# Performance work log

Hardware: AMD Instinct MI355X
Metric: run time of the kernel (lower is better)

## Reference

```python
"""Hybrid diffusion backbone (parallel head groups) over latent tokens with an un-noised context prefix.

Each of DEPTH layers:
  adaLN-modulated RMSNorm -> one combined input projection whose columns are partitioned into
    A: 2-D neighbourhood attention heads (8 x 128; 8x16 clamped grid window plus all context keys
       in one softmax; learned per-head 2-D relative position bias)
    B: Fourier mixing channel groups (4 x 128; real part of the 2-D DFT over positions x group channels)
    C: Hyena order-2 channels (512; centred width-3 short conv gates, two-sided implicit long filters
       applied through rfft / irfft with zero padding to 2L)
  -> per-group RMSNorm, concatenation over groups, one output projection, adaLN gate, residual add;
  adaLN-modulated RMSNorm -> gated MLP with a centred depthwise conv before the activation -> gate, residual.
Context tokens share all layer weights, are modulated by c_ctx and read only context tokens.

Inputs:  x (BATCH, SEQ, D_MODEL), c (BATCH, D_MODEL), ctx (BATCH, CTX_LEN, D_MODEL), c_ctx (D_MODEL,),
         per-layer weights stacked on a leading DEPTH axis.
Output:  (BATCH, SEQ, D_MODEL) latent stream after the final RMSNorm.
"""
import math
import jax
import jax.numpy as jnp
from jax import lax
import numpy as np

D_MODEL = 2048
BATCH = 2
SEQ = 16384
DEPTH = 4

GRID_W = 64
CTX_LEN = 256
D_MIX = D_MODEL
HEAD_DIM = 128
NA_WIDTH = D_MIX // 2
NA_HEADS = NA_WIDTH // HEAD_DIM
NA_KH = 8
NA_KW = 16
FN_WIDTH = D_MIX // 4
FN_GROUPS = 4
FN_GROUP_DIM = FN_WIDTH // FN_GROUPS
HY_WIDTH = D_MIX - NA_WIDTH - FN_WIDTH
HY_ORDER = 2
HY_BANDS = 16
HY_EMB = 1 + 2 * HY_BANDS
HY_FILTER_HIDDEN = 64
HY_FAST_DECAY = 0.3
HY_SLOW_DECAY = 1.5
HY_TARGET = 1e-2
HY_MIN_DECAY = math.log(HY_TARGET) / HY_SLOW_DECAY
HY_MAX_DECAY = math.log(HY_TARGET) / HY_FAST_DECAY
CONV_W = 3
D_FF = 11 * D_MODEL // 4
D_IN = 3 * NA_WIDTH + FN_WIDTH + (HY_ORDER + 1) * HY_WIDTH
N_MOD = 6
EPS = 1e-6


def rmsnorm(x, g):
    xf = x.astype(jnp.float32)
    y = xf * lax.rsqrt(jnp.mean(xf * xf, axis=-1, keepdims=True) + EPS)
    return (y * g.astype(jnp.float32)).astype(x.dtype)


def modulate(h, shift, scale):
    return h * (1 + scale) + shift


def dwconv_centred(x, w, b):
    L = x.shape[1]
    pad = CONV_W // 2
    xp = jnp.pad(x, ((0, 0), (pad, pad), (0, 0)))
    return sum(xp[:, j:j + L] * w[j] for j in range(CONV_W)) + b


def heads(t):
    return t.reshape(*t.shape[:-1], NA_HEADS, HEAD_DIM)


def split_projection(p):
    o1, o2, o3 = NA_WIDTH, 2 * NA_WIDTH, 3 * NA_WIDTH
    o4 = o3 + FN_WIDTH
    return p[..., :o1], p[..., o1:o2], p[..., o2:o3], p[..., o3:o4], p[..., o4:]


def neighbourhood_attention(q, k, v, kc, vc, rpb):
    B, L, H, Dh = q.shape
    rows = L // GRID_W
    kh = min(NA_KH, rows)
    n_loc = kh * NA_KW
    scale = Dh ** -0.5
    col = np.arange(GRID_W)
    col_start = np.clip(col - NA_KW // 2, 0, GRID_W - NA_KW)
    col_idx = col_start[:, None] + np.arange(NA_KW)[None, :]
    dcol = col_idx - col[:, None] + (NA_KW - 1)
    rpb_cols = rpb[:, :, dcol]
    kg = k.reshape(B, rows, GRID_W, H, Dh)
    vg = v.reshape(B, rows, GRID_W, H, Dh)
    q_rows = q.reshape(B, rows, GRID_W, H, Dh).transpose(1, 0, 2, 3, 4)

    def row_block(args):
        r, q_r = args
        r0 = jnp.clip(r - kh // 2, 0, rows - kh)
        k_rows = lax.dynamic_slice_in_dim(kg, r0, kh, axis=1)
        v_rows = lax.dynamic_slice_in_dim(vg, r0, kh, axis=1)
        k_win = jnp.take(k_rows, col_idx, axis=2)
        v_win = jnp.take(v_rows, col_idx, axis=2)
        drow = r0 + jnp.arange(kh) - r + (NA_KH - 1)
        bias = jnp.take(rpb_cols, drow, axis=1).transpose(0, 2, 1, 3)
        s_loc = jnp.einsum("bqhd,biqjhd->bhqij", q_r, k_win).astype(jnp.float32) * scale
        s_loc = s_loc + bias.astype(jnp.float32)
        s_ctx = jnp.einsum("bqhd,bchd->bhqc", q_r, kc).astype(jnp.float32) * scale
        s = jnp.concatenate([s_loc.reshape(B, H, GRID_W, n_loc), s_ctx], axis=-1)
        p = jax.nn.softmax(s, axis=-1).astype(v.dtype)
        p_loc = p[..., :n_loc].reshape(B, H, GRID_W, kh, NA_KW)
        return (jnp.einsum("bhqij,biqjhd->bqhd", p_loc, v_win)
                + jnp.einsum("bhqc,bchd->bqhd", p[..., n_loc:], vc))

    out = lax.map(row_block, (jnp.arange(rows), q_rows))
    return out.transpose(1, 0, 2, 3, 4).reshape(B, L, H * Dh)


def context_attention(qc, kc, vc):
    B, Lc, H, Dh = qc.shape
    s = jnp.einsum("bqhd,bkhd->bhqk", qc, kc).astype(jnp.float32) * (Dh ** -0.5)
    p = jax.nn.softmax(s, axis=-1).astype(vc.dtype)
    return jnp.einsum("bhqk,bkhd->bqhd", p, vc).reshape(B, Lc, H * Dh)


def fourier_mix(f):
    B, L, _ = f.shape
    fg = f.astype(jnp.float32).reshape(B, L, FN_GROUPS, FN_GROUP_DIM)
    y = jnp.fft.fft2(fg, axes=(1, 3), norm="ortho").real
    return y.reshape(B, L, FN_WIDTH).astype(f.dtype)


def hyena_kernel_spectrum(L, w1, b1, w2, b2, w3, freq):
    pos = jnp.arange(L, dtype=jnp.float32)[:, None]
    t = pos / max(L - 1, 1)
    bands = jnp.linspace(1e-4, HY_BANDS - 1, HY_BANDS, dtype=jnp.float32)
    ang = bands * (2.0 * math.pi / L) * pos
    z = jnp.concatenate([t, jnp.cos(ang), -jnp.sin(ang)], axis=-1)
    hdn = jnp.sin(freq * (z @ w1 + b1))
    hdn = jnp.sin(freq * (hdn @ w2 + b2))
    h = (hdn @ w3).astype(jnp.float32).reshape(L, HY_ORDER, 2, HY_WIDTH)
    deltas = jnp.linspace(HY_MIN_DECAY, HY_MAX_DECAY, HY_WIDTH, dtype=jnp.float32)
    h = h * jnp.exp(-t * jnp.abs(deltas))[:, None, None, :]
    hf, hb = h[:, :, 0], h[:, :, 1]
    kernel = jnp.concatenate([hf, jnp.zeros_like(hf[:1]), hb[:0:-1]], axis=0)
    return jnp.fft.rfft(kernel, axis=0)


def long_conv(z, k_spec, bias):
    L = z.shape[1]
    zf = z.astype(jnp.float32)
    y = jnp.fft.irfft(jnp.fft.rfft(zf, n=2 * L, axis=1) * k_spec, n=2 * L, axis=1)[:, :L]
    return (y + zf * bias).astype(z.dtype)


def hyena_mix(u, conv_w, conv_b, k_spec, bias):
    u = dwconv_centred(u, conv_w, conv_b)
    v, x1, x2 = jnp.split(u, HY_ORDER + 1, axis=-1)
    z = x1 * long_conv(v, k_spec[:, 0], bias[0])
    return x2 * long_conv(z, k_spec[:, 1], bias[1])


def merge_groups(a, f, hy, g):
    o1, o2 = NA_WIDTH, NA_WIDTH + FN_WIDTH
    return jnp.concatenate([rmsnorm(a, g[:o1]), rmsnorm(f, g[o1:o2]), rmsnorm(hy, g[o2:])], axis=-1)


def conv_gated_mlp(h, w_up, conv_w, conv_b, w_down):
    gate, up = jnp.split(h @ w_up, 2, axis=-1)
    return (jax.nn.gelu(dwconv_centred(gate, conv_w, conv_b), approximate=True) * up) @ w_down


def setup_inputs(seed: int = 0) -> dict:
    key = jax.random.key(seed)
    ks = jax.random.split(key, 26)

    def nrm(k, shape, s):
        return s * jax.random.normal(k, shape, dtype=jnp.float32)

    def gain(k, shape):
        return 1.0 + 0.02 * jax.random.normal(k, shape, dtype=jnp.float32)

    return {
        "x": nrm(ks[0], (BATCH, SEQ, D_MODEL), 1.0),
        "c": nrm(ks[1], (BATCH, D_MODEL), 1.0),
        "ctx": nrm(ks[2], (BATCH, CTX_LEN, D_MODEL), 1.0),
        "c_ctx": nrm(ks[3], (D_MODEL,), 1.0),
        "ada_w": nrm(ks[4], (DEPTH, D_MODEL, N_MOD * D_MODEL), 0.3 * D_MODEL ** -0.5),
        "ada_b": nrm(ks[5], (DEPTH, N_MOD * D_MODEL), 0.02),
        "norm1_g": gain(ks[6], (DEPTH, D_MODEL)),
        "norm2_g": gain(ks[7], (DEPTH, D_MODEL)),
        "w_in": nrm(ks[8], (DEPTH, D_MODEL, D_IN), D_MODEL ** -0.5),
        "na_rpb": nrm(ks[9], (DEPTH, NA_HEADS, 2 * NA_KH - 1, 2 * NA_KW - 1), 0.02),
        "hy_conv_w": nrm(ks[10], (DEPTH, CONV_W, (HY_ORDER + 1) * HY_WIDTH), CONV_W ** -0.5),
        "hy_conv_b": nrm(ks[11], (DEPTH, (HY_ORDER + 1) * HY_WIDTH), 0.02),
        "hy_w1": nrm(ks[12], (DEPTH, HY_EMB, HY_FILTER_HIDDEN), HY_EMB ** -0.5),
        "hy_b1": nrm(ks[13], (DEPTH, HY_FILTER_HIDDEN), 0.02),
        "hy_w2": nrm(ks[14], (DEPTH, HY_FILTER_HIDDEN, HY_FILTER_HIDDEN), HY_FILTER_HIDDEN ** -0.5),
        "hy_b2": nrm(ks[15], (DEPTH, HY_FILTER_HIDDEN), 0.02),
        "hy_w3": nrm(ks[16], (DEPTH, HY_FILTER_HIDDEN, HY_ORDER * 2 * HY_WIDTH), HY_FILTER_HIDDEN ** -0.5),
        "hy_freq": gain(ks[17], (DEPTH, HY_FILTER_HIDDEN)),
        "hy_bias": nrm(ks[18], (DEPTH, HY_ORDER, HY_WIDTH), 0.1),
        "mix_norm_g": gain(ks[19], (DEPTH, D_MIX)),
        "w_out": nrm(ks[20], (DEPTH, D_MIX, D_MODEL), D_MIX ** -0.5),
        "ffn_w_up": nrm(ks[21], (DEPTH, D_MODEL, 2 * D_FF), D_MODEL ** -0.5),
        "ffn_conv_w": nrm(ks[22], (DEPTH, CONV_W, D_FF), CONV_W ** -0.5),
        "ffn_conv_b": nrm(ks[23], (DEPTH, D_FF), 0.02),
        "ffn_w_down": nrm(ks[24], (DEPTH, D_FF, D_MODEL), D_FF ** -0.5),
        "final_norm_g": gain(ks[25], (D_MODEL,)),
    }


def reference(x, c, ctx, c_ctx, ada_w, ada_b, norm1_g, norm2_g, w_in, na_rpb,
              hy_conv_w, hy_conv_b, hy_w1, hy_b1, hy_w2, hy_b2, hy_w3, hy_freq, hy_bias,
              mix_norm_g, w_out, ffn_w_up, ffn_conv_w, ffn_conv_b, ffn_w_down, final_norm_g):
    L = x.shape[1]
    Lc = ctx.shape[1]
    xc = ctx
    s_lat = jax.nn.silu(c)
    s_ctx = jax.nn.silu(c_ctx)
    for l in range(DEPTH):
        update_ctx = l < DEPTH - 1
        mod = (s_lat @ ada_w[l] + ada_b[l])[:, None, :]
        sh1, sc1, g1, sh2, sc2, g2 = jnp.split(mod, N_MOD, axis=-1)
        mod_c = s_ctx @ ada_w[l] + ada_b[l]
        csh1, csc1, cg1, csh2, csc2, cg2 = jnp.split(mod_c, N_MOD, axis=-1)
        filt = (hy_w1[l], hy_b1[l], hy_w2[l], hy_b2[l], hy_w3[l], hy_freq[l])

        h = modulate(rmsnorm(x, norm1_g[l]), sh1, sc1)
        hc = modulate(rmsnorm(xc, norm1_g[l]), csh1, csc1)
        q, k, v, f, hy = split_projection(h @ w_in[l])
        if update_ctx:
            qc, kc, vc, fc, hyc = split_projection(hc @ w_in[l])
        else:
            kc, vc = jnp.split(hc @ w_in[l][:, NA_WIDTH:3 * NA_WIDTH], 2, axis=-1)
        kc_h, vc_h = heads(kc), heads(vc)
        a = neighbourhood_attention(heads(q), heads(k), heads(v), kc_h, vc_h, na_rpb[l])
        y = merge_groups(a, fourier_mix(f),
                         hyena_mix(hy, hy_conv_w[l], hy_conv_b[l], hyena_kernel_spectrum(L, *filt), hy_bias[l]),
                         mix_norm_g[l])
        x = x + g1 * (y @ w_out[l])
        if update_ctx:
            ac = context_attention(heads(qc), kc_h, vc_h)
            yc = merge_groups(ac, fourier_mix(fc),
                              hyena_mix(hyc, hy_conv_w[l], hy_conv_b[l], hyena_kernel_spectrum(Lc, *filt), hy_bias[l]),
                              mix_norm_g[l])
            xc = xc + cg1 * (yc @ w_out[l])

        ffn = (ffn_w_up[l], ffn_conv_w[l], ffn_conv_b[l], ffn_w_down[l])
        x = x + g2 * conv_gated_mlp(modulate(rmsnorm(x, norm2_g[l]), sh2, sc2), *ffn)
        if update_ctx:
            xc = xc + cg2 * conv_gated_mlp(modulate(rmsnorm(xc, norm2_g[l]), csh2, csc2), *ffn)
    return rmsnorm(x, final_norm_g)
```

## Files before the change

kernel.hip:

```cpp
#include <hip/hip_runtime.h>
#include <cstdio>
#include <cstdint>
namespace pg8 {
#define PG8_LAS __attribute__((address_space(3)))
typedef unsigned short bf16_t;
typedef short bf16x8 __attribute__((ext_vector_type(8)));
typedef float f32x4 __attribute__((ext_vector_type(4)));
typedef unsigned u32x4 __attribute__((ext_vector_type(4)));
constexpr int BM = 256, BK = 64, HALF = 128, HTB = HALF * BK * 2  , STAGE_BYTES = 8 * HTB, NXCD = 8, WGM = 8;

__host__ __device__ __forceinline__ int lds_byte(int r, int c) { const int st = (r >> 4) * 2 + (c >> 5), rr = r & 15, cc = c & 31, ob = rr * 64 + cc * 2; return st * 1024 + (ob ^ (((ob >> 9) & 1) << 5)); }
__host__ __device__ __forceinline__ void stage_rc(int b, int& R, int& C) { const int st = b / 1024, sb = b % 1024, swz = sb ^ (((sb >> 9) & 1) << 5); R = (st >> 1) * 16 + swz / 64; C = (st & 1) * 32 + (swz % 64) / 2; }
__host__ __device__ __forceinline__ int perm32(int rho) { const int n = rho >> 4, i = rho & 15; return 8 * (i >> 2) + 4 * n + (i & 3); }

struct Unit { int pm, pn, type; };

__device__ __forceinline__ void map_unit(int w, int nwg, int nM, int nN, Unit& u) {
    { const int q = nwg / NXCD, r = nwg % NXCD, xcd = w % NXCD, off = w / NXCD; w = (xcd < r ? xcd * (q + 1) : r * (q + 1) + (xcd - r) * q) + off; }
    const int nig = WGM * nN, gid = w / nig, fm = gid * WGM, gsz = (nM - fm) < WGM ? (nM - fm) : WGM;
    u.pm = fm + ((w % nig) % gsz); u.pn = (w % nig) / gsz;
}
struct Sched2 {
    int n1, nM1, nN1, n2, nM2, nN2, G, c; const char *A1, *B1, *A2, *B2; size_t tstep;
    __device__ __forceinline__ bool next(int i, Unit& u) const {
// ... 119 lines not shown
    if constexpr (!ALIGN_EPI) { if (wr == 0) PG8_BAR; }
    PG8_BAR;
    if constexpr (Epi::AFTER_DRAIN) { E.fused(acc, cur, wr, wc, fr, fq, lds, wid, lane); S.done(cur); }
#undef PG8_SA
#undef PG8_SB
#undef PG8_STAGE
#undef PG8_LDA
#undef PG8_LDB
#undef PG8_MMA
#undef PG8_WAIT_V
#undef PG8_WAIT_L
#undef PG8_BAR
#undef PG8_SCHED
}
}

constexpr int NWAVES = 8, NTHR = 512;
constexpr int DM = 2048, BATCH = 2, SEQ = 16384, DEPTH = 4, GRIDW = 64, GROWS = 256, CTXL = 256;
constexpr int NAW = 1024, NHEAD = 8, HDIM = 128, FNW = 512, HYW = 512, DFF = 5632, DIN = 5120, NMOD = 6;
constexpr int ML = BATCH * SEQ, MC = BATCH * CTXL, MT = ML + MC;
constexpr int PML = ML / 256, PMT = MT / 256;
constexpr int NEDGE = MT / 64 * 2;
constexpr float EPS = 1e-6f;
constexpr float LOG2E = 1.4426950408889634f;
constexpr float QSCALE = 0.08838834764831845f * LOG2E;
constexpr float HY_MIN_DECAY = -3.0701134573253945f, HY_MAX_DECAY = -15.350567286626973f;

constexpr size_t MiB = 1u << 20;
constexpr size_t WS_CTL = 0, CTL_ZERO_BYTES = 1 * MiB;
constexpr size_t WS_MOD = 1 * MiB;
constexpr size_t WS_XC = 2 * MiB;
constexpr size_t WS_HFC = 6 * MiB;
constexpr size_t WS_HF = 8 * MiB;
constexpr size_t WS_WIN = WS_HF + 128 * MiB;
constexpr size_t WS_WOUT = WS_WIN + 80 * MiB;
constexpr size_t WS_WUP = WS_WOUT + 32 * MiB;
constexpr size_t WS_WDN = WS_WUP + 176 * MiB;
constexpr size_t WS_H = WS_WDN + 88 * MiB;
constexpr size_t WS_QK = WS_H + 130 * MiB;
constexpr size_t WS_VT = WS_QK + 130 * MiB;
constexpr size_t WS_T32 = WS_VT + 65 * MiB;
constexpr size_t WS_A = WS_T32 + 260 * MiB;
constexpr size_t WS_HID = WS_QK;
constexpr size_t WS_EDGE = WS_A + 65 * MiB;
constexpr size_t EDGE_ELEMS = (size_t)NEDGE * DFF;
constexpr size_t WS_KS = WS_EDGE + 68 * MiB;
constexpr size_t WS_END = WS_KS + 64 * MiB;
static_assert((size_t)MT * DFF * 2 <= WS_EDGE - WS_QK, "hidden overlay");
static_assert(3 * EDGE_ELEMS * 4 <= 68 * MiB, "edge buffers");
static_assert((size_t)MT * DM * 2 == 130 * MiB && (size_t)1024 * MT * 2 == 65 * MiB && (size_t)2048 * MT * 4 == 260 * MiB, "sizes");
constexpr int CW_BAR = 4096;

constexpr int RING_BYTES = 131072;
constexpr int XTRA_OFF = RING_BYTES, XTRA_BYTES = 20480;
constexpr int MISC_OFF = XTRA_OFF + XTRA_BYTES;
constexpr int LDS_BYTES = MISC_OFF + 256;

#define GAS __attribute__((address_space(1)))
#define LAS __attribute__((address_space(3)))
typedef unsigned short bf16;
typedef unsigned v4u __attribute__((ext_vector_type(4)));
typedef unsigned v2u __attribute__((ext_vector_type(2)));
typedef float f32x4 __attribute__((ext_vector_type(4)));
typedef float f32x2 __attribute__((ext_vector_type(2)));
typedef short bf16x8 __attribute__((ext_vector_type(8)));
#define LDS_WAIT() asm volatile("s_waitcnt lgkmcnt(0)" ::: "memory")
__device__ __forceinline__ unsigned f2bf(float f) { unsigned u = __builtin_bit_cast(unsigned, f); return (u + 0x7fffu + ((u >> 16) & 1u)) >> 16; }
__device__ __forceinline__ unsigned pk2(float lo, float hi) { return f2bf(lo) | (f2bf(hi) << 16); }
__device__ __forceinline__ float bf2f(unsigned short b) { return __builtin_bit_cast(float, (unsigned)b << 16); }
__device__ __forceinline__ f32x2 cmul(f32x2 a, f32x2 b) { return (f32x2){a.x * b.x - a.y * b.y, a.x * b.y + a.y * b.x}; }
__device__ __forceinline__ f32x2 cconj(f32x2 a) { return (f32x2){a.x, -a.y}; }
__device__ __forceinline__ float lane_read(float v, int src_lane) { return __builtin_bit_cast(float, __builtin_amdgcn_ds_bpermute(src_lane << 2, __builtin_bit_cast(int, v))); }
__device__ __forceinline__ float wave_sum(float v, int lane) {
#pragma unroll
    for (int o = 1; o < 64; o <<= 1) v += lane_read(v, lane ^ o);
    return v;
}
__device__ __forceinline__ float gelu_tanh(float x) {
    const float t = x * (1.0f + 0.044715f * x * x) * (-2.302208198f);
    const float e = __builtin_amdgcn_exp2f(t);
    return x * __builtin_amdgcn_rcpf(1.0f + e);
}
#define XB_LAS_DEFINED
#define XB_TMO      128
#define XB_XCNT(j)  (256  + 64 * (j))
#define XB_XSUB(j)  (1280 + 64 * (j))
#define XB_XGEN(j)  (2304 + 64 * (j))
#define XB_TOP      3328
#define XB_TOPGEN   3392
#define XCD_BAR_WORDS 3456
#define XB_SPIN_CAP (1u << 18)

__device__ __forceinline__ unsigned xb_ld(unsigned* p)              { return __hip_atomic_load(p, __ATOMIC_RELAXED, __HIP_MEMORY_SCOPE_AGENT); }
__device__ __forceinline__ unsigned xb_add(unsigned* p, unsigned v) { return __hip_atomic_fetch_add(p, v, __ATOMIC_RELAXED, __HIP_MEMORY_SCOPE_AGENT); }
__device__ __forceinline__ unsigned xb_xcc_id() { return (unsigned)__builtin_amdgcn_s_getreg((3 << 11) | 20) & 0xFu; }
#define XB_SPIN(cond, bar) do { unsigned _sp = 0; while (cond) { __builtin_amdgcn_s_sleep(1); \
    if ((++_sp & 255u) == 0u) { if (xb_ld(&(bar)[XB_TMO])) break; if (_sp > XB_SPIN_CAP) { atomicAdd(&(bar)[XB_TMO], 1u); break; } } } } while (0)

struct XcdBarrier {
    unsigned* bar; unsigned x;
    volatile LAS unsigned* st;
};

__device__ __forceinline__ XcdBarrier xcd_barrier_post(unsigned* bar, volatile LAS unsigned* st) {
    XcdBarrier b; b.bar = bar; b.x = xb_xcc_id(); b.st = st;
    if (threadIdx.x == 0) (void)xb_add(&bar[XB_XCNT(b.x)], 1u);
    return b;
}
// ... 314 lines not shown
            const int rbase = u.pm * 256 + ai * 128 + wr * 64;
            const unsigned eb0 = (unsigned)((rbase >> 6) << 1) * (unsigned)DFF, eb3 = eb0 + (unsigned)DFF;
#pragma unroll
            for (int n = 0; n < 2; ++n) {
                const unsigned hc = hc0 + 4u * (unsigned)n;
                const pg8::f32x4 w0 = *(const GAS pg8::f32x4*)&cw[hc], w1 = *(const GAS pg8::f32x4*)&cw[(unsigned)DFF + hc], w2 = *(const GAS pg8::f32x4*)&cw[2u * (unsigned)DFF + hc], bb = *(const GAS pg8::f32x4*)&cb[hc];
                if (e0) { *(GAS pg8::f32x4*)&EG[eb0 + hc] = acc[ai][0][0][n]; *(GAS pg8::f32x4*)&EU[eb0 + hc] = acc[ai][1][0][n]; }
                if (e3) { *(GAS pg8::f32x4*)&EG[eb3 + hc] = acc[ai][0][3][n]; *(GAS pg8::f32x4*)&EU[eb3 + hc] = acc[ai][1][3][n]; }
#pragma unroll
                for (int j = 0; j < 4; ++j) {
                    float pr[4], nx[4], gg[4];
#pragma unroll
                    for (int m = 0; m < 4; ++m) { gg[m] = acc[ai][0][m][n][j]; pr[m] = lane_read(gg[m], src_prev); nx[m] = lane_read(gg[m], src_next); }
#pragma unroll
                    for (int m = 0; m < 4; ++m) {
                        const float pv = fr > 0 ? pr[m] : (m > 0 ? pr[m > 0 ? m - 1 : 0] : 0.f);
                        const float nv = fr < 15 ? nx[m] : (m < 3 ? nx[m < 3 ? m + 1 : 3] : 0.f);
                        const float cv = w0[j] * pv + w1[j] * gg[m] + w2[j] * nv + bb[j];
                        if (m == 0) { if (e0) EP[eb0 + hc + (unsigned)j] = cv; } if (m == 3) { if (e3) EP[eb3 + hc + (unsigned)j] = cv; }
                        acc[ai][0][m][n][j] = gelu_tanh(cv) * acc[ai][1][m][n][j];
                    }
                }
                asm volatile("" ::: "memory"); __builtin_amdgcn_sched_barrier(0);
            }
#pragma unroll
            for (int m = 0; m < 4; ++m) {
                if (!((m == 0 && e0) || (m == 3 && e3))) {
                    const pg8::f32x4 v0 = acc[ai][0][m][0], v1 = acc[ai][0][m][1];
                    v4u w; w.x = pg8::cvt_pk_bf16(v0[0], v0[1]); w.y = pg8::cvt_pk_bf16(v0[2], v0[3]); w.z = pg8::cvt_pk_bf16(v1[0], v1[1]); w.w = pg8::cvt_pk_bf16(v1[2], v1[3]);
                    *(GAS v4u*)&HID[(unsigned)(rbase + m * 16 + fr) * (unsigned)DFF + hc0] = w;
                }
            }
        }
    }
};
__device__ __forceinline__ void edge_fix_phase(Frame& F, int l, bool with_ctx) {
    const GAS float* EG = WSP(float, WS_EDGE); const GAS float* EP = EG + EDGE_ELEMS; const GAS float* EU = EP + EDGE_ELEMS;
    const GAS float* cw = IN(ffn_conv_w) + (size_t)l * 3 * DFF;
    GAS bf16* HID = WSP(bf16, WS_HID);
    const int ne = with_ctx ? NEDGE : ML / 64 * 2, total = ne * (DFF / 4);
    for (int i = F.vcu * NTHR + F.tid; i < total; i += F.G * NTHR) {
        const int e = i / (DFF / 4), c = (i % (DFF / 4)) * 4;
        const int r = (e >> 1) * 64 + (e & 1) * 63;
        f32x4 p = *(const GAS f32x4*)(EP + (size_t)e * DFF + c);
        if (e & 1) { const int nr = r + 1; if (nr != SEQ && nr != ML && nr != ML + CTXL && nr != MT) p += *(const GAS f32x4*)(cw + 2 * DFF + c) * *(const GAS f32x4*)(EG + (size_t)(e + 1) * DFF + c); }
        else { if (r != 0 && r != SEQ && r != ML && r != ML + CTXL) p += *(const GAS f32x4*)(cw + c) * *(const GAS f32x4*)(EG + (size_t)(e - 1) * DFF + c); }
        const f32x4 up = *(const GAS f32x4*)(EU + (size_t)e * DFF + c);
        v2u o; o.x = pk2(gelu_tanh(p.x) * up.x, gelu_tanh(p.y) * up.y); o.y = pk2(gelu_tanh(p.z) * up.z, gelu_tanh(p.w) * up.w);
        *(GAS v2u*)(HID + (size_t)r * DFF + c) = o;
    }
}

#define MFMA16(a, b, c) __builtin_amdgcn_mfma_f32_16x16x32_bf16((a), (b), (c), 0, 0, 0)
struct AttnChunk { bf16x8 kf[2][4]; bf16x8 vf[8]; };
__device__ __forceinline__ void attn_load(AttnChunk& C, const GAS bf16* kbase  , const GAS bf16* vbase  , int q, int g) {
#pragma unroll
    for (int T = 0; T < 2; ++T) { const int kk = 8 * (q >> 2) + 4 * T + (q & 3);
#pragma unroll
        for (int dc = 0; dc < 4; ++dc) C.kf[T][dc] = *(const GAS bf16x8*)(kbase + (size_t)kk * 2048 + 32 * dc + 8 * g); }
#pragma unroll
    for (int dt = 0; dt < 8; ++dt) C.vf[dt] = *(const GAS bf16x8*)(vbase + (size_t)(16 * dt + q) * MT + 8 * g);
}
__device__ __forceinline__ void attn_compute(const AttnChunk& C, const bf16x8 (&qf)[4], f32x4 (&o)[8], float& mrun, float& lsum, int lane, int g,
                                             bool masked, int keycol0, int cs, const LAS float* brow  , int cq) {
    f32x4 s[2];
#pragma unroll
    for (int T = 0; T < 2; ++T) { s[T] = (f32x4){0.f, 0.f, 0.f, 0.f};
#pragma unroll
        for (int dc = 0; dc < 4; ++dc) s[T] = MFMA16(C.kf[T][dc], qf[dc], s[T]); }
    if (masked) {
#pragma unroll
        for (int T = 0; T < 2; ++T)
#pragma unroll
            for (int i = 0; i < 4; ++i) { const int keycol = keycol0 + 8 * g + 4 * T + i; const bool ok = keycol >= cs && keycol < cs + 16;
                const int dcol = keycol - cq + 15; const float bv = brow[ok ? dcol : 0];
                s[T][i] = ok ? s[T][i] + bv : -1e30f; }
    }
    float cm = fmaxf(fmaxf(fmaxf(s[0][0], s[0][1]), fmaxf(s[0][2], s[0][3])), fmaxf(fmaxf(s[1][0], s[1][1]), fmaxf(s[1][2], s[1][3])));
    cm = fmaxf(cm, lane_read(cm, lane ^ 16)); cm = fmaxf(cm, lane_read(cm, lane ^ 32));
    const float mnew = fmaxf(mrun, cm), alpha = __builtin_amdgcn_exp2f(mrun - mnew);
    mrun = mnew;
    float p[8]; float ps = 0.f;
#pragma unroll
    for (int T = 0; T < 2; ++T)
#pragma unroll
        for (int i = 0; i < 4; ++i) { p[4 * T + i] = __builtin_amdgcn_exp2f(s[T][i] - mnew); ps += p[4 * T + i]; }
    lsum = lsum * alpha + ps;
    v4u pw; pw.x = pg8::cvt_pk_bf16(p[0], p[1]); pw.y = pg8::cvt_pk_bf16(p[2], p[3]); pw.z = pg8::cvt_pk_bf16(p[4], p[5]); pw.w = pg8::cvt_pk_bf16(p[6], p[7]);
    const bf16x8 pf = __builtin_bit_cast(bf16x8, pw);
#pragma unroll
    for (int dt = 0; dt < 8; ++dt) { o[dt] = o[dt] * alpha; o[dt] = MFMA16(C.vf[dt], pf, o[dt]); }
}
__device__ __forceinline__ void attn_tile(Frame& F, bool is_lat, int b, int h, int r, int c0, int qrow0, const LAS float* bias_h) {
    const GAS bf16* QK = WSP(bf16, WS_QK); const GAS bf16* VT = WSP(bf16, WS_VT); GAS bf16* A = WSP(bf16, WS_A);
    const int q = F.lane & 15, g = F.lane >> 4;
    bf16x8 qf[4];
    { const GAS bf16* qp = QK + (size_t)(qrow0 + q) * 2048 + h * 128 + 8 * g;
#pragma unroll
      for (int dc = 0; dc < 4; ++dc) qf[dc] = *(const GAS bf16x8*)(qp + 32 * dc); }
    f32x4 o[8];
#pragma unroll
    for (int dt = 0; dt < 8; ++dt) o[dt] = (f32x4){0.f, 0.f, 0.f, 0.f};
    float mrun = -1e30f, lsum = 0.f;
    const int r0 = min(max(r - 4, 0), GROWS - 8), kc0 = min(max(c0 - 8, 0), 32), cq = c0 + q, cs = min(max(cq - 8, 0), 48);
    const GAS bf16* kh = QK + 1024 + h * 128; const GAS bf16* vh = VT + (size_t)(h * 128) * MT;
#define ATT_TOK(c) ((c) < 8 ? b * SEQ + (r0 + (c)) * GRIDW + kc0 : ML + b * CTXL + 32 * ((c) - 8))
#define ATT_LOAD(C, c) do { const int tok_ = ATT_TOK(c); attn_load(C, kh + (size_t)tok_ * 2048, vh + tok_, q, g); } while (0)
#define ATT_COMP(C, c) attn_compute(C, qf, o, mrun, lsum, F.lane, g, (c) < 8, kc0, cs, bias_h + (r0 + ((c) < 8 ? (c) : 0) - r + 7) * 31, cq)
    AttnChunk CA, CB;
    const int cbeg = is_lat ? 0 : 8;
    ATT_LOAD(CA, cbeg);
    for (int c = cbeg; c < 16; c += 2) {
        ATT_LOAD(CB, c + 1); __builtin_amdgcn_sched_barrier(0);
        ATT_COMP(CA, c); __builtin_amdgcn_sched_barrier(0);
        if (c + 2 < 16) ATT_LOAD(CA, c + 2);
        __builtin_amdgcn_sched_barrier(0);
        ATT_COMP(CB, c + 1); __builtin_amdgcn_sched_barrier(0);
    }
#undef ATT_TOK
#undef ATT_LOAD
#undef ATT_COMP
    lsum += lane_read(lsum, F.lane ^ 16); lsum += lane_read(lsum, F.lane ^ 32);
    const float inv = 1.0f / lsum;
    GAS bf16* ap = A + (size_t)(qrow0 + q) * 1024 + h * 128 + 4 * g;
#pragma unroll
    for (int dt = 0; dt < 8; ++dt) { v2u w; w.x = pg8::cvt_pk_bf16(o[dt][0] * inv, o[dt][1] * inv); w.y = pg8::cvt_pk_bf16(o[dt][2] * inv, o[dt][3] * inv); *(GAS v2u*)(ap + 16 * dt) = w; }
}
__device__ __forceinline__ void attn_phase(Frame& F, int l, bool with_ctx) {
    LAS float* bias = (LAS float*)(F.lds + XTRA_OFF);
    const GAS float* p_rpb = IN(na_rpb) + (size_t)l * NHEAD * 465;
    for (int i = F.tid; i < NHEAD * 465; i += NTHR) bias[i] = p_rpb[i] * LOG2E;
    __syncthreads();
    const int gw = F.vcu * NWAVES + F.wave, NGW = F.G * NWAVES;
    for (int job = gw; job < 2048; job += NGW) {
        const int combo = job >> 5, rb = job & 31, b = combo >> 5, h = (combo >> 2) & 7, c0 = 16 * (combo & 3);
        for (int rr = 0; rr < 8; ++rr) { const int r = rb * 8 + rr; attn_tile(F, true, b, h, r, c0, b * SEQ + r * GRIDW + c0, bias + h * 465); }
    }
    if (with_ctx)
        for (int job = gw; job < 256; job += NGW) { const int b = job >> 7, h = (job >> 4) & 7, t = job & 15; attn_tile(F, false, b, h, 0, 0, ML + b * CTXL + 16 * t, bias + h * 465); }
    __syncthreads();
}

constexpr int FFTN = 16384, FFT_PHYS = FFTN + FFTN / 16;
__device__ __forceinline__ int phys(int i) { return i + ((i >> 6) << 2); }
__device__ __forceinline__ f32x2 tw32k(const LAS f32x2* TH, const LAS f32x2* TL, int n) { return cmul(TH[n >> 7], TL[n & 127]); }
template <bool INV> __device__ __forceinline__ void r4(f32x2& x0, f32x2& x1, f32x2& x2, f32x2& x3) {
    const f32x2 a = x0 + x2, c = x0 - x2, b = x1 + x3, e = x1 - x3;
    const f32x2 d = INV ? (f32x2){-e.y, e.x} : (f32x2){e.y, -e.x};
    x0 = a + b; x1 = c + d; x2 = a - b; x3 = c - d;
}
template <bool INV> __device__ __forceinline__ void dft16(f32x2 (&x)[16]) {
#pragma unroll
    for (int b = 0; b < 4; ++b) r4<INV>(x[b], x[4 + b], x[8 + b], x[12 + b]);
    const float sg = INV ? -1.f : 1.f;
    const f32x2 W1 = {0.92387953251f, -0.38268343236f * sg}, W2 = {0.70710678118f, -0.70710678118f * sg}, W3 = {0.38268343236f, -0.92387953251f * sg},
                W4 = {0.f, -1.f * sg}, W6 = {-0.70710678118f, -0.70710678118f * sg}, W9 = {-0.92387953251f, 0.38268343236f * sg};
    x[5] = cmul(x[5], W1); x[9] = cmul(x[9], W2); x[13] = cmul(x[13], W3);
    x[6] = cmul(x[6], W2); x[10] = cmul(x[10], W4); x[14] = cmul(x[14], W6);
    x[7] = cmul(x[7], W3); x[11] = cmul(x[11], W6); x[15] = cmul(x[15], W9);
#pragma unroll
    for (int c = 0; c < 4; ++c) r4<INV>(x[4 * c], x[4 * c + 1], x[4 * c + 2], x[4 * c + 3]);
}
template <bool INV> __device__ __forceinline__ void bfly16(f32x2 (&x)[16], const LAS f32x2* TH, const LAS f32x2* TL, int tw) {
    f32x2 W = tw32k(TH, TL, tw); if (INV) W.y = -W.y;
    if (INV) { f32x2 p = W;
#pragma unroll
        for (int q = 1; q < 16; ++q) { x[q] = cmul(x[q], p); if (q < 15) p = cmul(p, W); } }
    dft16<INV>(x);
    if (!INV) { f32x2 p = W;
#pragma unroll
        for (int r = 1; r < 16; ++r) { x[4 * (r & 3) + (r >> 2)] = cmul(x[4 * (r & 3) + (r >> 2)], p); if (r < 15) p = cmul(p, W); } }
}
template <bool INV> __device__ __forceinline__ void pass16(LAS f32x2* X, const LAS f32x2* TH, const LAS f32x2* TL, int base, int stride, int tw) {
    f32x2 x[16];
#pragma unroll
    for (int q = 0; q < 16; ++q) x[q] = X[base + q * stride];
    bfly16<INV>(x, TH, TL, tw);
#pragma unroll
    for (int c = 0; c < 4; ++c)
#pragma unroll
        for (int d = 0; d < 4; ++d) X[base + (c + 4 * d) * stride] = x[4 * c + d];
}
template <bool INV> __device__ __forceinline__ void pass16_s4(LAS f32x2* X, const LAS f32x2* TH, const LAS f32x2* TL, int blk, int h) {
    LAS f32x4* P = (LAS f32x4*)(X + blk * 68 + 2 * h);
    f32x2 xa[16], xb[16];
#pragma unroll
    for (int q = 0; q < 16; ++q) { const f32x4 v = P[2 * q]; xa[q] = (f32x2){v.x, v.y}; xb[q] = (f32x2){v.z, v.w}; }
    bfly16<INV>(xa, TH, TL, (2 * h) * 512); bfly16<INV>(xb, TH, TL, (2 * h + 1) * 512);
#pragma unroll
    for (int c = 0; c < 4; ++c)
#pragma unroll
        for (int d = 0; d < 4; ++d) P[2 * (c + 4 * d)] = (f32x4){xa[4 * c + d].x, xa[4 * c + d].y, xb[4 * c + d].x, xb[4 * c + d].y};
// ... 124 lines not shown
    const float sc = 6.9053396600248786e-4f;
#pragma unroll 2
    for (int i = 0; i < 8; ++i) { const int g = LT() + NTHR * i, k0 = 4 * g; f32x4 oa, ob;
#pragma unroll
        for (int e = 0; e < 4; ++e) { const int k = k0 + e; const f32x2 u = X[freq_pos(k)], v = X[freq_pos((FFTN - k) & (FFTN - 1))];
            if (m != 0) { oa[e] = u.x * sc; ob[e] = v.x * sc; } else { oa[e] = (u.x + v.x) * (0.5f * sc); ob[e] = (u.y + v.y) * (0.5f * sc); } }
        *(GAS f32x4*)(ra + k0) = oa; *(GAS f32x4*)(rb + k0) = ob; }
    __syncthreads();
}
__device__ __forceinline__ void hyena_ctx(Frame& F, int l, int ch, LAS float* S) {
    GAS float* T32 = WSP(float, WS_T32);
    GAS float* hv = T32 + (size_t)(512 + ch) * MT + ML; const GAS float* hx1 = T32 + (size_t)(1024 + ch) * MT + ML; const GAS float* hx2 = T32 + (size_t)(1536 + ch) * MT + ML;
    const GAS float* cw = IN(hy_conv_w) + (size_t)l * 3 * 1536; const GAS float* cb = IN(hy_conv_b) + (size_t)l * 1536;
    const GAS float* HFC = WSP(float, WS_HFC); const GAS float* p_hb = IN(hy_bias) + (size_t)l * 2 * HYW + ch;
    LAS float* zb = S; LAS float* hfl = S + 512; LAS float* hbl = S + 768;
    const int n = F.tid & 255, b = F.tid >> 8;
    __syncthreads();
    zb[b * 256 + n] = conv3(hv + b * CTXL, n, CTXL, cw[ch], cw[1536 + ch], cw[3072 + ch], cb[ch]);
    for (int o = 0; o < 2; ++o) {
        if (F.tid < 256) hfl[n] = HFC[(size_t)(o * 1024 + ch) * CTXL + n]; else hbl[n] = HFC[(size_t)(o * 1024 + 512 + ch) * CTXL + n];
        __syncthreads();
        float y = 0.f;
        for (int mI = 0; mI < CTXL; ++mI) { const int d = n - mI; y += zb[b * 256 + mI] * (d >= 0 ? hfl[d] : hbl[CTXL + d]); }
        y += p_hb[o * HYW] * zb[b * 256 + n];
        const GAS float* hx = o == 0 ? hx1 : hx2; const int xo = o == 0 ? 512 : 1024;
        const float r = conv3(hx + b * CTXL, n, CTXL, cw[xo + ch], cw[1536 + xo + ch], cw[3072 + xo + ch], cb[xo + ch]) * y;
        __syncthreads();
        if (o == 0) zb[b * 256 + n] = r; else hv[b * CTXL + n] = r;
        __syncthreads();
    }
}
__device__ __forceinline__ void fourier_ctx(Frame& F, int item, LAS float* S) {
    GAS float* T32 = WSP(float, WS_T32);
    const int b = item >> 5, gq = (item >> 3) & 3, m0 = (item & 7) * 8;
    LAS float* cs = S; LAS float* re = S + 256; LAS float* im = S + 256 + 2048;
    __syncthreads();
    if (F.tid < 256) cs[F.tid] = cospif((float)F.tid * (1.0f / 128.0f));
    for (int i = F.tid; i < 8 * 256; i += NTHR) { const int mm = i >> 8, n = i & 255;
        re[i] = T32[(size_t)(gq * 128 + m0 + mm) * MT + ML + b * CTXL + n]; im[i] = T32[(size_t)(gq * 128 + 64 + m0 + mm) * MT + ML + b * CTXL + n]; }
    __syncthreads();
    const int k = F.tid & 255, mh = F.tid >> 8;
    const float sc = 5.5242717280199031e-3f;
    for (int mq = 0; mq < 4; ++mq) { const int mm = mh * 4 + mq, m = m0 + mm;
        float cr = 0.f, ci = 0.f, sr = 0.f, si = 0.f;
        for (int n = 0; n < 256; ++n) { const int ix = (k * n) & 255; const float c = cs[ix], sn = cs[(ix - 64) & 255]; const float a = re[mm * 256 + n], bq = im[mm * 256 + n];
            cr += a * c; ci += bq * c; sr += a * sn; si += bq * sn; }
        float oa, ob;
        if (m != 0) { oa = cr + si; ob = cr - si; } else { oa = cr; ob = ci; }
        T32[(size_t)(gq * 128 + m) * MT + ML + b * CTXL + k] = oa * sc; T32[(size_t)(gq * 128 + 64 + m) * MT + ML + b * CTXL + k] = ob * sc; }
    __syncthreads();
}
__device__ __forceinline__ void fft_phase(Frame& F, int l, bool with_ctx) {
    LAS f32x2* X = (LAS f32x2*)F.lds;
    LAS f32x2* TH = (LAS f32x2*)(F.lds + XTRA_OFF + 16384); LAS f32x2* TL = TH + 128;
    if (F.tid < 256) { const int a = F.tid & 127; const float fr = F.tid < 128 ? (float)(128 * a) * (1.0f / 16384.0f) : (float)a * (1.0f / 16384.0f);
        float sn, cn; sincospif(fr, &sn, &cn); (F.tid < 128 ? TH : TL)[a] = (f32x2){cn, -sn}; }
    __syncthreads();
    for (int ch = F.vcu; ch < HYW; ch += F.G) hyena_latent(F, l, ch, X, TH, TL, WSP(f32x2, WS_KS) + (size_t)F.vcu * 2 * FFTN);
    for (int fu = F.vcu; fu < 512; fu += F.G) fourier_latent(F, fu >> 8, (fu >> 6) & 3, fu & 63, X, TH, TL);
    if (with_ctx) {
        LAS float* S = (LAS float*)F.lds;
        for (int ch = F.vcu; ch < HYW; ch += F.G) hyena_ctx(F, l, ch, S);
        for (int it = F.vcu; it < 64; it += F.G) fourier_ctx(F, it, S);
    }
}

__device__ __forceinline__ void merge_phase(Frame& F, int l, bool with_ctx) {
    const GAS bf16* A = WSP(bf16, WS_A); const GAS float* T32 = WSP(float, WS_T32); GAS bf16* H = WSP(bf16, WS_H);
    const GAS float* gain = IN(mix_norm_g) + (size_t)l * DM;
    LAS float* tile = (LAS float*)F.lds;
    const int TI = with_ctx ? 65 : 64;
    for (int it = F.vcu; it < 512; it += F.G) {
        const int tok0 = it * TI;
        for (int tk = F.wave; tk < TI; tk += NWAVES) {
            const size_t row = (size_t)(tok0 + tk);
            const v4u r0 = *(const GAS v4u*)(A + row * 1024 + 8 * F.lane), r1 = *(const GAS v4u*)(A + row * 1024 + 512 + 8 * F.lane);
            float v[16];
            v[0] = bf2f(r0.x & 0xffff); v[1] = bf2f(r0.x >> 16); v[2] = bf2f(r0.y & 0xffff); v[3] = bf2f(r0.y >> 16); v[4] = bf2f(r0.z & 0xffff); v[5] = bf2f(r0.z >> 16); v[6] = bf2f(r0.w & 0xffff); v[7] = bf2f(r0.w >> 16);
            v[8] = bf2f(r1.x & 0xffff); v[9] = bf2f(r1.x >> 16); v[10] = bf2f(r1.y & 0xffff); v[11] = bf2f(r1.y >> 16); v[12] = bf2f(r1.z & 0xffff); v[13] = bf2f(r1.z >> 16); v[14] = bf2f(r1.w & 0xffff); v[15] = bf2f(r1.w >> 16);
            float ss = 0.f;
#pragma unroll
            for (int j = 0; j < 16; ++j) ss += v[j] * v[j];
            const float rstd = 1.0f / sqrtf(wave_sum(ss, F.lane) * (1.0f / NAW) + EPS);
            const f32x4 g0 = *(const GAS f32x4*)(gain + 8 * F.lane), g1 = *(const GAS f32x4*)(gain + 8 * F.lane + 4), g2 = *(const GAS f32x4*)(gain + 512 + 8 * F.lane), g3 = *(const GAS f32x4*)(gain + 512 + 8 * F.lane + 4);
            v4u o0, o1;
            o0.x = pk2(v[0] * rstd * g0.x, v[1] * rstd * g0.y); o0.y = pk2(v[2] * rstd * g0.z, v[3] * rstd * g0.w); o0.z = pk2(v[4] * rstd * g1.x, v[5] * rstd * g1.y); o0.w = pk2(v[6] * rstd * g1.z, v[7] * rstd * g1.w);
            o1.x = pk2(v[8] * rstd * g2.x, v[9] * rstd * g2.y); o1.y = pk2(v[10] * rstd * g2.z, v[11] * rstd * g2.w); o1.z = pk2(v[12] * rstd * g3.x, v[13] * rstd * g3.y); o1.w = pk2(v[14] * rstd * g3.z, v[15] * rstd * g3.w);
            *(GAS v4u*)(H + row * DM + 8 * F.lane) = o0; *(GAS v4u*)(H + row * DM + 512 + 8 * F.lane) = o1;
        }
        for (int grp = 0; grp < 2; ++grp) {
            __syncthreads();
            for (int c8 = F.wave * 64; c8 < F.wave * 64 + 64; c8 += 8) {
                float v[8], w[8];
#pragma unroll
                for (int u = 0; u < 8; ++u) { const GAS float* src = T32 + (size_t)(grp * 512 + c8 + u) * MT + tok0; v[u] = src[F.lane]; w[u] = (TI > 64 && F.lane == 0) ? src[64] : 0.f; }
#pragma unroll
                for (int u = 0; u < 8; ++u) { tile[(c8 + u) * 65 + F.lane] = v[u]; if (TI > 64 && F.lane == 0) tile[(c8 + u) * 65 + 64] = w[u]; }
            }
            __syncthreads();
            for (int tk = F.wave; tk < TI; tk += NWAVES) {
                float vv[8]; float ss = 0.f;
#pragma unroll
                for (int i = 0; i < 8; ++i) { const int chn = F.lane + 64 * i; int srow = chn;
                    if (grp == 0) { const int cc = chn & 127; srow = (chn & ~127) + (cc <= 64 ? cc : 192 - cc); }
                    vv[i] = tile[srow * 65 + tk]; ss += vv[i] * vv[i]; }
                const float rstd = 1.0f / sqrtf(wave_sum(ss, F.lane) * (1.0f / 512.0f) + EPS);
                GAS bf16* hp = H + (size_t)(tok0 + tk) * DM + NAW + grp * 512;
#pragma unroll
                for (int i = 0; i < 8; ++i) { const int chn = F.lane + 64 * i; hp[chn] = (bf16)f2bf(vv[i] * rstd * gain[NAW + grp * 512 + chn]); }
            }
        }
    }
}

#define REFRESH(F) do { int t_ = threadIdx.x; asm volatile("" : "+v"(t_)); F.tid = t_; F.lane = t_ & 63; F.wave = __builtin_amdgcn_readfirstlane(t_ >> 6); \
    GAS unsigned char* w_ = args.ws; asm volatile("" : "+s"(w_)); F.ws = w_; GAS float* o_ = args.out; asm volatile("" : "+s"(o_)); F.out = o_; } while (0)
#ifndef REP_P1
#define REP_P1 1
#endif
#ifndef REP_P6
#define REP_P6 1
#endif
#ifndef REP_ATT
#define REP_ATT 1
#endif
#ifndef REP_THIN
#define REP_THIN 1
#endif
__device__ __forceinline__ int opaque_int(int v) { asm volatile("" : "+s"(v)); return v; }
__global__ void __launch_bounds__(NTHR, 2) fwd_kernel(Args args) {
    extern __shared__ __attribute__((aligned(16))) unsigned char lds[];
    Frame F;
    F.lds = (LAS unsigned char*)lds;
    F.tid = threadIdx.x; F.lane = F.tid & 63; F.wave = __builtin_amdgcn_readfirstlane(F.tid >> 6);
    F.G = gridDim.x; { const int bx = blockIdx.x; F.vcu = (F.G % 8 == 0) ? (bx % 8) * (F.G / 8) + bx / 8 : bx; }
    F.ws = args.ws; F.out = args.out;
    volatile LAS unsigned* MISC = (volatile LAS unsigned*)(F.lds + MISC_OFF);
    for (int u = F.tid; u < 64; u += NTHR) MISC[u] = 0u;
    __syncthreads();
    XcdBarrier bar = xcd_barrier_post((unsigned*)(F.ws + WS_CTL) + CW_BAR, MISC + 8);
    LAS unsigned char* ring = F.lds;
#define GRID_BAR() do { unsigned* bp_ = bar.bar; unsigned bx_ = bar.x; asm volatile("" : "+s"(bp_), "+s"(bx_)); XcdBarrier b_ = bar; b_.bar = bp_; b_.x = bx_; xcd_barrier(b_); } while (0)


#if !defined(OFF_PA)
    REFRESH(F); pa_adaln(F); __syncthreads(); pa_weights(F);
#endif

    GRID_BAR();

    for (int l = 0; l < DEPTH; ++l) {
        const bool uc = l < DEPTH - 1;
        const int npm = uc ? PMT : PML;
        const GAS float* MODL = WSP(float, WS_MOD) + (size_t)l * 3 * (NMOD * DM);

#if !defined(OFF_P0)
        for (int rep = 0, nrep = opaque_int(REP_THIN); rep < nrep; ++rep) { REFRESH(F); norm_phase(F, l, 0, true); __syncthreads();
 REFRESH(F); filter_phase(F, l, uc); __syncthreads(); }
#endif

        GRID_BAR();
        {
            const char* Hb = (const char*)WSP(bf16, WS_H); const char* Wb = (const char*)(WSP(bf16, WS_WIN) + (size_t)l * DIN * DM);
            pg8::Sched2 S; S.n1 = PMT * 8; S.nM1 = PMT; S.nN1 = 8; S.n2 = 12 * PMT; S.nM2 = 12; S.nN2 = PMT; S.G = F.G; S.c = (int)blockIdx.x;
            S.A1 = Hb; S.B1 = Wb; S.A2 = Wb + (size_t)2048 * DM * 2; S.B2 = Hb; S.tstep = (size_t)256 * DM * 2;
            EpiIn E{WSP(bf16, WS_QK), WSP(bf16, WS_VT), WSP(float, WS_T32)};

#if !defined(OFF_P1)
            for (int rep = 0, nrep = opaque_int(REP_P1); rep < nrep; ++rep) { pg8::gemm_phase<EpiIn, pg8::Sched2, true, true>(ring, DM, S, E); __syncthreads(); }
#endif

        }
        GRID_BAR();

#if !defined(OFF_ATT)
        for (int rep = 0, nrep = opaque_int(REP_ATT); rep < nrep; ++rep) { REFRESH(F); attn_phase(F, l, uc); }
#endif
#if !defined(OFF_FFT)
        REFRESH(F); fft_phase(F, l, uc);
#endif

        GRID_BAR();

#if !defined(OFF_P3)
        for (int rep = 0, nrep = opaque_int(REP_THIN); rep < nrep; ++rep) { REFRESH(F); merge_phase(F, l, uc); __syncthreads(); }
#endif

        GRID_BAR();
        {
            pg8::Sched2 S; S.n1 = npm * 8; S.nM1 = npm; S.nN1 = 8; S.n2 = 0; S.nM2 = 1; S.nN2 = 1; S.G = F.G; S.c = (int)blockIdx.x;
            S.A1 = (const char*)WSP(bf16, WS_H); S.B1 = (const char*)(WSP(bf16, WS_WOUT) + (size_t)l * DM * DM); S.A2 = S.A1; S.B2 = S.B1; S.tstep = (size_t)256 * DM * 2;
            EpiRes E{l == 0 ? IN(x) : F.out, l == 0 ? IN(ctx) : WSP(float, WS_XC), F.out, WSP(float, WS_XC), MODL + 2 * DM};

#if !defined(OFF_P4)
            pg8::gemm_phase<EpiRes, pg8::Sched2, true, true>(ring, DM, S, E);
#endif

        }
        GRID_BAR();
// ... 58 lines not shown
```

Baseline: 18.78 ms.

## Stage per-head context K/V in LDS and reorganize attention work per workgroup

Attention jobs are regrouped so that each workgroup handles one (batch, head) slice, with its 8 waves covering 2 row blocks by 4 column blocks. The 256 context keys and values for that head are copied once into padded LDS buffers, and every wave reads the context chunks from LDS instead of global memory. K and V loads are also split so V is fetched per chunk, which reduces register pressure from double-buffering full K+V chunks. The extra LDS region grows, the fft twiddle table moves, and a repeat loop is added around preprocessing for profiling. The costs are an added barrier per workgroup iteration and the LDS staging traffic; the context-token attention is now run by only a subset of waves.

Result: faster. 17.94 ms (-4.5%).

```diff
diff --git a/kernel.hip b/kernel.hip
--- a/kernel.hip
+++ b/kernel.hip
@@ -195,8 +195,11 @@
 constexpr int CW_BAR = 4096;
 
 constexpr int RING_BYTES = 131072;
-constexpr int XTRA_OFF = RING_BYTES, XTRA_BYTES = 20480;
+constexpr int XTRA_OFF = RING_BYTES, XTRA_BYTES = 28672;
 constexpr int MISC_OFF = XTRA_OFF + XTRA_BYTES;
+constexpr int TW_OFF = XTRA_OFF + 24576;
+constexpr int ATT_KC_OFF = 0, ATT_KC_PITCH = 272, ATT_VC_OFF = 256 * ATT_KC_PITCH, ATT_VC_PITCH = 528, ATT_BIAS_OFF = ATT_VC_OFF + 128 * ATT_VC_PITCH;
+static_assert(ATT_BIAS_OFF + 8 * 465 * 4 <= TW_OFF, "attention LDS map");
 constexpr int LDS_BYTES = MISC_OFF + 256;
 
 #define GAS __attribute__((address_space(1)))
@@ -617,16 +620,30 @@
 }
 
 #define MFMA16(a, b, c) __builtin_amdgcn_mfma_f32_16x16x32_bf16((a), (b), (c), 0, 0, 0)
-struct AttnChunk { bf16x8 kf[2][4]; bf16x8 vf[8]; };
-__device__ __forceinline__ void attn_load(AttnChunk& C, const GAS bf16* kbase  , const GAS bf16* vbase  , int q, int g) {
+struct AttnK { bf16x8 kf[2][4]; };
+struct AttnV { bf16x8 vf[8]; };
+__device__ __forceinline__ void attn_load_k(AttnK& C, const GAS bf16* kbase  , int q, int g) {
+#pragma unroll
+    for (int T = 0; T < 2; ++T) { const unsigned koff = (unsigned)((8 * (q >> 2) + 4 * T + (q & 3)) * 2048 + 8 * g);
+#pragma unroll
+        for (int dc = 0; dc < 4; ++dc) C.kf[T][dc] = *(const GAS bf16x8*)(kbase + koff + 32 * dc); }
+}
+__device__ __forceinline__ void attn_load_v(AttnV& C, const GAS bf16* vbase  , int q, int g) {
+    const unsigned voff = (unsigned)(q * MT + 8 * g);
+#pragma unroll
+    for (int dt = 0; dt < 8; ++dt) { const GAS bf16* vrow = vbase + (size_t)dt * 16 * MT; C.vf[dt] = *(const GAS bf16x8*)(vrow + voff); }
+}
+__device__ __forceinline__ void attn_load_k_ctx(AttnK& C, const LAS unsigned char* KC, int cc, int q, int g) {
 #pragma unroll
     for (int T = 0; T < 2; ++T) { const int kk = 8 * (q >> 2) + 4 * T + (q & 3);
 #pragma unroll
-        for (int dc = 0; dc < 4; ++dc) C.kf[T][dc] = *(const GAS bf16x8*)(kbase + (size_t)kk * 2048 + 32 * dc + 8 * g); }
-#pragma unroll
-    for (int dt = 0; dt < 8; ++dt) C.vf[dt] = *(const GAS bf16x8*)(vbase + (size_t)(16 * dt + q) * MT + 8 * g);
-}
-__device__ __forceinline__ void attn_compute(const AttnChunk& C, const bf16x8 (&qf)[4], f32x4 (&o)[8], float& mrun, float& lsum, int lane, int g,
+        for (int dc = 0; dc < 4; ++dc) C.kf[T][dc] = *(const LAS bf16x8*)(KC + (32 * cc + kk) * ATT_KC_PITCH + (32 * dc + 8 * g) * 2); }
+}
+__device__ __forceinline__ void attn_load_v_ctx(AttnV& C, const LAS unsigned char* VC, int cc, int q, int g) {
+#pragma unroll
+    for (int dt = 0; dt < 8; ++dt) C.vf[dt] = *(const LAS bf16x8*)(VC + (16 * dt + q) * ATT_VC_PITCH + (32 * cc + 8 * g) * 2);
+}
+__device__ __forceinline__ void attn_compute(const AttnK& C, const AttnV& V, const bf16x8 (&qf)[4], f32x4 (&o)[8], float& mrun, float& lsum, int lane, int g,
                                              bool masked, int keycol0, int cs, const LAS float* brow  , int cq) {
     f32x4 s[2];
 #pragma unroll
@@ -654,7 +671,7 @@
     v4u pw; pw.x = pg8::cvt_pk_bf16(p[0], p[1]); pw.y = pg8::cvt_pk_bf16(p[2], p[3]); pw.z = pg8::cvt_pk_bf16(p[4], p[5]); pw.w = pg8::cvt_pk_bf16(p[6], p[7]);
     const bf16x8 pf = __builtin_bit_cast(bf16x8, pw);
 #pragma unroll
-    for (int dt = 0; dt < 8; ++dt) { o[dt] = o[dt] * alpha; o[dt] = MFMA16(C.vf[dt], pf, o[dt]); }
+    for (int dt = 0; dt < 8; ++dt) { o[dt] = o[dt] * alpha; o[dt] = MFMA16(V.vf[dt], pf, o[dt]); }
 }
 __device__ __forceinline__ void attn_tile(Frame& F, bool is_lat, int b, int h, int r, int c0, int qrow0, const LAS float* bias_h) {
     const GAS bf16* QK = WSP(bf16, WS_QK); const GAS bf16* VT = WSP(bf16, WS_VT); GAS bf16* A = WSP(bf16, WS_A);
@@ -670,20 +687,22 @@
     const int r0 = min(max(r - 4, 0), GROWS - 8), kc0 = min(max(c0 - 8, 0), 32), cq = c0 + q, cs = min(max(cq - 8, 0), 48);
     const GAS bf16* kh = QK + 1024 + h * 128; const GAS bf16* vh = VT + (size_t)(h * 128) * MT;
 #define ATT_TOK(c) ((c) < 8 ? b * SEQ + (r0 + (c)) * GRIDW + kc0 : ML + b * CTXL + 32 * ((c) - 8))
-#define ATT_LOAD(C, c) do { const int tok_ = ATT_TOK(c); attn_load(C, kh + (size_t)tok_ * 2048, vh + tok_, q, g); } while (0)
-#define ATT_COMP(C, c) attn_compute(C, qf, o, mrun, lsum, F.lane, g, (c) < 8, kc0, cs, bias_h + (r0 + ((c) < 8 ? (c) : 0) - r + 7) * 31, cq)
-    AttnChunk CA, CB;
+#define ATT_LOADK(C, c) do { if ((c) < 8) { const int tok_ = ATT_TOK(c); attn_load_k(C, kh + (size_t)tok_ * 2048, q, g); } else attn_load_k_ctx(C, F.lds + ATT_KC_OFF, (c) - 8, q, g); } while (0)
+#define ATT_LOADV(C, c) do { if ((c) < 8) { const int tok_ = ATT_TOK(c); attn_load_v(C, vh + tok_, q, g); } else attn_load_v_ctx(C, F.lds + ATT_VC_OFF, (c) - 8, q, g); } while (0)
+#define ATT_COMP(C, V, c) attn_compute(C, V, qf, o, mrun, lsum, F.lane, g, (c) < 8, kc0, cs, bias_h + (r0 + ((c) < 8 ? (c) : 0) - r + 7) * 31, cq)
+    AttnK KA, KB; AttnV VV;
     const int cbeg = is_lat ? 0 : 8;
-    ATT_LOAD(CA, cbeg);
+    ATT_LOADK(KA, cbeg);
     for (int c = cbeg; c < 16; c += 2) {
-        ATT_LOAD(CB, c + 1); __builtin_amdgcn_sched_barrier(0);
-        ATT_COMP(CA, c); __builtin_amdgcn_sched_barrier(0);
-        if (c + 2 < 16) ATT_LOAD(CA, c + 2);
+        ATT_LOADV(VV, c); ATT_LOADK(KB, c + 1); __builtin_amdgcn_sched_barrier(0);
+        ATT_COMP(KA, VV, c); __builtin_amdgcn_sched_barrier(0);
+        ATT_LOADV(VV, c + 1); if (c + 2 < 16) ATT_LOADK(KA, c + 2);
         __builtin_amdgcn_sched_barrier(0);
-        ATT_COMP(CB, c + 1); __builtin_amdgcn_sched_barrier(0);
+        ATT_COMP(KB, VV, c + 1); __builtin_amdgcn_sched_barrier(0);
     }
 #undef ATT_TOK
-#undef ATT_LOAD
+#undef ATT_LOADK
+#undef ATT_LOADV
 #undef ATT_COMP
     lsum += lane_read(lsum, F.lane ^ 16); lsum += lane_read(lsum, F.lane ^ 32);
     const float inv = 1.0f / lsum;
@@ -692,17 +711,26 @@
     for (int dt = 0; dt < 8; ++dt) { v2u w; w.x = pg8::cvt_pk_bf16(o[dt][0] * inv, o[dt][1] * inv); w.y = pg8::cvt_pk_bf16(o[dt][2] * inv, o[dt][3] * inv); *(GAS v2u*)(ap + 16 * dt) = w; }
 }
 __device__ __forceinline__ void attn_phase(Frame& F, int l, bool with_ctx) {
-    LAS float* bias = (LAS float*)(F.lds + XTRA_OFF);
+    LAS float* bias = (LAS float*)(F.lds + ATT_BIAS_OFF);
     const GAS float* p_rpb = IN(na_rpb) + (size_t)l * NHEAD * 465;
     for (int i = F.tid; i < NHEAD * 465; i += NTHR) bias[i] = p_rpb[i] * LOG2E;
-    __syncthreads();
-    const int gw = F.vcu * NWAVES + F.wave, NGW = F.G * NWAVES;
-    for (int job = gw; job < 2048; job += NGW) {
-        const int combo = job >> 5, rb = job & 31, b = combo >> 5, h = (combo >> 2) & 7, c0 = 16 * (combo & 3);
+    const GAS bf16* QK = WSP(bf16, WS_QK); const GAS bf16* VT = WSP(bf16, WS_VT);
+    for (int wgi = F.vcu; wgi < 256; wgi += F.G) {
+        const int bh = wgi >> 4, b = bh >> 3, h = bh & 7, sub = wgi & 15;
+        __syncthreads();
+#pragma unroll 4
+        for (int i = F.tid; i < 256 * 16; i += NTHR) { const int row = i >> 4, pc = i & 15;
+            *(LAS v4u*)(F.lds + ATT_KC_OFF + row * ATT_KC_PITCH + pc * 16) = *(const GAS v4u*)(QK + (size_t)(ML + b * CTXL + row) * 2048 + 1024 + h * 128 + 8 * pc); }
+#pragma unroll 4
+        for (int i = F.tid; i < 128 * 32; i += NTHR) { const int row = i >> 5, pc = i & 31;
+            *(LAS v4u*)(F.lds + ATT_VC_OFF + row * ATT_VC_PITCH + pc * 16) = *(const GAS v4u*)(VT + (size_t)(h * 128 + row) * MT + ML + b * CTXL + 8 * pc); }
+        __syncthreads();
+        const int rb = sub * 2 + (F.wave >> 2), c0 = 16 * (F.wave & 3);
         for (int rr = 0; rr < 8; ++rr) { const int r = rb * 8 + rr; attn_tile(F, true, b, h, r, c0, b * SEQ + r * GRIDW + c0, bias + h * 465); }
-    }
-    if (with_ctx)
-        for (int job = gw; job < 256; job += NGW) { const int b = job >> 7, h = (job >> 4) & 7, t = job & 15; attn_tile(F, false, b, h, 0, 0, ML + b * CTXL + 16 * t, bias + h * 465); }
+        if (with_ctx) {
+            if ((F.wave & 3) == 0) { const int t = sub; if ((F.wave >> 2) == (t & 1)) attn_tile(F, false, b, h, 0, 0, ML + b * CTXL + 16 * t, bias + h * 465); }
+        }
+    }
     __syncthreads();
 }
 
@@ -933,7 +961,7 @@
 }
 __device__ __forceinline__ void fft_phase(Frame& F, int l, bool with_ctx) {
     LAS f32x2* X = (LAS f32x2*)F.lds;
-    LAS f32x2* TH = (LAS f32x2*)(F.lds + XTRA_OFF + 16384); LAS f32x2* TL = TH + 128;
+    LAS f32x2* TH = (LAS f32x2*)(F.lds + TW_OFF); LAS f32x2* TL = TH + 128;
     if (F.tid < 256) { const int a = F.tid & 127; const float fr = F.tid < 128 ? (float)(128 * a) * (1.0f / 16384.0f) : (float)a * (1.0f / 16384.0f);
         float sn, cn; sincospif(fr, &sn, &cn); (F.tid < 128 ? TH : TL)[a] = (f32x2){cn, -sn}; }
     __syncthreads();
@@ -1005,6 +1033,9 @@
 #ifndef REP_ATT
 #define REP_ATT 1
 #endif
+#ifndef REP_PA
+#define REP_PA 1
+#endif
 #ifndef REP_THIN
 #define REP_THIN 1
 #endif
@@ -1025,7 +1056,7 @@
 
 
 #if !defined(OFF_PA)
-    REFRESH(F); pa_adaln(F); __syncthreads(); pa_weights(F);
+    for (int rep = 0, nrep = opaque_int(REP_PA); rep < nrep; ++rep) { REFRESH(F); pa_adaln(F); __syncthreads(); pa_weights(F); __syncthreads(); }
 #endif
 
     GRID_BAR();
```
